# Kernel tuning notes

Hardware: AMD Instinct MI355X
Metric: run time of the kernel (lower is better)

Reference implementation:

```python
import math
import jax, jax.numpy as jnp
from jax import lax

D_MODEL = 2048
BATCH = 16
SEQ = 2048
DEPTH = 2

CHUNK = 64
EPS = 1e-6
NEG_INF = -1e30
ROPE_THETA = 500000.0

N_HEADS_A = 8
HEAD_DIM = 128
ROT_DIM = HEAD_DIM // 4
N_IDX_HEADS = 8
IDX_DIM = 64
IDX_ROT_DIM = IDX_DIM // 4
TOPK_MAX = 256
Q_BLOCK = 128
WIDTH_A = N_HEADS_A * HEAD_DIM

WIDTH_B = D_MODEL // 4
SSM_GROUP = 16
N_SSM_GROUPS = WIDTH_B // SSM_GROUP
SSM_STATE = 64

WIDTH_C = D_MODEL // 4
POOL_WINDOWS = (2, 4, 8, 16)
POOL_GROUP = WIDTH_C // 4

N_BRANCH = 3

D_FF = 5504
CONV_WIDTH = 3

Q_W = WIDTH_A
K_W = HEAD_DIM
V_W = HEAD_DIM
QI_W = N_IDX_HEADS * IDX_DIM
KI_W = IDX_DIM
WI_W = N_IDX_HEADS
U_W = WIDTH_B
P_W = WIDTH_C
IN_SPLITS = (Q_W, Q_W + K_W, Q_W + K_W + V_W, Q_W + K_W + V_W + QI_W,
             Q_W + K_W + V_W + QI_W + KI_W, Q_W + K_W + V_W + QI_W + KI_W + WI_W,
             Q_W + K_W + V_W + QI_W + KI_W + WI_W + U_W)
D_IN = Q_W + K_W + V_W + QI_W + KI_W + WI_W + U_W + P_W


def rms_norm(x, g):
    xf = x.astype(jnp.float32)
    y = xf * lax.rsqrt(jnp.mean(xf * xf, axis=-1, keepdims=True) + EPS)
    return (y * g.astype(jnp.float32)).astype(x.dtype)


def partial_rope(x, pos, rot_dim):
    half = rot_dim // 2
    inv_freq = ROPE_THETA ** (-jnp.arange(half, dtype=jnp.float32) * (2.0 / rot_dim))
    ang = pos.astype(jnp.float32)[..., None] * inv_freq
    cos = jnp.cos(ang)[:, :, None, :]
    sin = jnp.sin(ang)[:, :, None, :]
    xf = x.astype(jnp.float32)
    x1 = xf[..., :half]
    x2 = xf[..., half:rot_dim]
    out = jnp.concatenate([x1 * cos - x2 * sin, x2 * cos + x1 * sin, xf[..., rot_dim:]], axis=-1)
    return out.astype(x.dtype)


def dsa_attention(q, k, v, qi, ki, wi, n_topk):
    B, L, H, dh = q.shape
    nb = L // Q_BLOCK
    key_pos = jnp.arange(L)
    kf = k.astype(jnp.float32)
    vf = v.astype(jnp.float32)
    kif = ki.astype(jnp.float32)

    def block(args):
        bi, qb, qib, wib = args
        qpos = bi * Q_BLOCK + jnp.arange(Q_BLOCK)
        limit = (qpos // CHUNK + 1) * CHUNK
        admissible = key_pos[None, :] < limit[:, None]
        s = jnp.einsum('bqhd,bsd->bqhs', qib.astype(jnp.float32), kif) * (IDX_DIM ** -0.5)
        idx_score = jnp.einsum('bqhs,bqh->bqs', jax.nn.relu(s), wib.astype(jnp.float32))
        idx_score = jnp.where(admissible[None], idx_score, NEG_INF)
        top_val, top_idx = lax.top_k(idx_score, n_topk)
        valid = top_val > NEG_INF * 0.5
        kg = jax.vmap(lambda kk, ii: kk[ii])(kf, top_idx)
        vg = jax.vmap(lambda vv, ii: vv[ii])(vf, top_idx)
        logits = jnp.einsum('bqhd,bqkd->bqhk', qb.astype(jnp.float32), kg) * (dh ** -0.5)
        logits = jnp.where(valid[:, :, None, :], logits, NEG_INF)
        probs = jax.nn.softmax(logits, axis=-1)
        o = jnp.einsum('bqhk,bqkd->bqhd', probs, vg)
        return o.astype(q.dtype)

    qs = q.reshape(B, nb, Q_BLOCK, H, dh).transpose(1, 0, 2, 3, 4)
    qis = qi.reshape(B, nb, Q_BLOCK, N_IDX_HEADS, IDX_DIM).transpose(1, 0, 2, 3, 4)
    wis = wi.reshape(B, nb, Q_BLOCK, N_IDX_HEADS).transpose(1, 0, 2, 3)
    out = lax.map(block, (jnp.arange(nb), qs, qis, wis))
    return out.transpose(1, 0, 2, 3, 4).reshape(B, L, H * dh)


def s5_mixer(u, a_re, a_im, b_re, b_im, c_re, c_im, d_skip, log_dt, w_glu):
    B, L, _ = u.shape
    G, P, I = N_SSM_GROUPS, SSM_STATE, SSM_GROUP
    f32 = jnp.float32
    uf = u.astype(f32).reshape(B, L, G, I)
    lam = lax.complex(a_re.astype(f32), a_im.astype(f32))
    dt = jnp.exp(log_dt.astype(f32))[:, None]
    lam_bar = jnp.exp(lam * dt)
    b_bar = ((lam_bar - 1.0) / lam)[..., None] * lax.complex(b_re.astype(f32), b_im.astype(f32))
    bu = jnp.einsum('gpi,blgi->blgp', b_bar, uf.astype(jnp.complex64))
    a_elems = jnp.broadcast_to(lam_bar, (1, L, G, P))

    def combine(left, right):
        a_l, b_l = left
        a_r, b_r = right
        return a_r * a_l, a_r * b_l + b_r

    _, states = lax.associative_scan(combine, (a_elems, bu), axis=1)
    c_t = lax.complex(c_re.astype(f32), c_im.astype(f32))
    y = jnp.einsum('gip,blgp->blgi', c_t, states).real + d_skip.astype(f32).reshape(G, I) * uf
    y = jax.nn.gelu(y.reshape(B, L, WIDTH_B))
    y = y * jax.nn.sigmoid(y @ w_glu.astype(f32))
    return y.astype(u.dtype)


def pool_mixer(p, w_pool, pool_scale):
    B, L, _ = p.shape
    pf = p.astype(jnp.float32)
    cs = jnp.pad(jnp.cumsum(pf, axis=1), ((0, 0), (1, 0), (0, 0)))
    t1 = jnp.arange(1, L + 1, dtype=jnp.float32)
    outs = []
    for g, w in enumerate(POOL_WINDOWS):
        sl = slice(g * POOL_GROUP, (g + 1) * POOL_GROUP)
        upper = cs[:, 1:, sl]
        lower = jnp.pad(cs[:, :L + 1 - w, sl], ((0, 0), (w - 1, 0), (0, 0)))
        mean = (upper - lower) / jnp.minimum(t1, float(w))[None, :, None]
        outs.append(mean - pf[:, :, sl])
    pooled = jnp.stack(outs, axis=2)
    y = jnp.einsum('blgi,gio->blgo', pooled, w_pool.astype(jnp.float32)).reshape(B, L, WIDTH_C)
    return (y * pool_scale.astype(jnp.float32)).astype(p.dtype)


def hybrid_mixer(h, positions, n_topk, w_in, g_q, g_k, a_re, a_im, b_re, b_im, c_re, c_im,
                 d_skip, log_dt, w_glu, w_pool, pool_scale, p_a, p_b, p_c, w_gate, b_gate, w_out):
    B, L, _ = h.shape
    proj = h @ w_in
    q, k, v, qi, ki, wi, u, p = jnp.split(proj, IN_SPLITS, axis=-1)
    q = partial_rope(rms_norm(q.reshape(B, L, N_HEADS_A, HEAD_DIM), g_q), positions, ROT_DIM)
    k = partial_rope(rms_norm(k, g_k)[:, :, None, :], positions, ROT_DIM)[:, :, 0]
    qi = partial_rope(qi.reshape(B, L, N_IDX_HEADS, IDX_DIM), positions, IDX_ROT_DIM)
    ki = partial_rope(ki[:, :, None, :], positions, IDX_ROT_DIM)[:, :, 0]
    o_a = dsa_attention(q, k, v, qi, ki, wi * (N_IDX_HEADS ** -0.5), n_topk)
    o_b = s5_mixer(u, a_re, a_im, b_re, b_im, c_re, c_im, d_skip, log_dt, w_glu)
    o_c = pool_mixer(p, w_pool, pool_scale)
    merged = jax.nn.sigmoid(h @ w_gate[0] + b_gate[0]) * (o_a @ p_a)
    merged = merged + jax.nn.sigmoid(h @ w_gate[1] + b_gate[1]) * (o_b @ p_b)
    merged = merged + jax.nn.sigmoid(h @ w_gate[2] + b_gate[2]) * (o_c @ p_c)
    return merged @ w_out


def conv_ffn(h, w_up, conv_w, conv_b, w_down):
    L = h.shape[1]
    a, b = jnp.split(h @ w_up, 2, axis=-1)
    a_pad = jnp.pad(a, ((0, 0), (CONV_WIDTH - 1, 0), (0, 0)))
    a_conv = conv_b + a_pad[:, 0:L] * conv_w[0]
    for j in range(1, CONV_WIDTH):
        a_conv = a_conv + a_pad[:, j:j + L] * conv_w[j]
    return (jax.nn.silu(a_conv) * b) @ w_down


def setup_inputs(seed: int = 0) -> dict:
    key = jax.random.key(seed)
    ks = jax.random.split(key, 40)
    f32 = jnp.float32
    G, P, I = N_SSM_GROUPS, SSM_STATE, SSM_GROUP

    def nrm(k, shape, scale):
        return jax.random.normal(k, shape, f32) * scale

    x = nrm(ks[0], (BATCH, SEQ, D_MODEL), 1.0)
    c = nrm(ks[1], (BATCH, D_MODEL), 1.0)
    offsets = jax.random.randint(ks[2], (BATCH, 1), 0, 64) * CHUNK
    positions = (offsets + jnp.arange(SEQ, dtype=jnp.int32)[None, :]).astype(jnp.int32)
    return {
        "x": x,
        "c": c,
        "positions": positions,
        "w_ada": nrm(ks[3], (DEPTH, D_MODEL, 6 * D_MODEL), 0.5 * D_MODEL ** -0.5),
        "b_ada": nrm(ks[4], (DEPTH, 6 * D_MODEL), 0.02),
        "g_norm1": 1.0 + nrm(ks[5], (DEPTH, D_MODEL), 0.02),
        "g_norm2": 1.0 + nrm(ks[6], (DEPTH, D_MODEL), 0.02),
        "w_in": nrm(ks[7], (DEPTH, D_MODEL, D_IN), D_MODEL ** -0.5),
        "g_q": 1.0 + nrm(ks[8], (DEPTH, HEAD_DIM), 0.02),
        "g_k": 1.0 + nrm(ks[9], (DEPTH, HEAD_DIM), 0.02),
        "a_re": -0.5 * (1.0 + nrm(ks[10], (DEPTH, G, P), 0.01)),
        "a_im": math.pi * jnp.arange(P, dtype=f32)[None, None, :] + nrm(ks[11], (DEPTH, G, P), 0.01),
        "b_re": nrm(ks[12], (DEPTH, G, P, I), (2.0 * I) ** -0.5),
        "b_im": nrm(ks[13], (DEPTH, G, P, I), (2.0 * I) ** -0.5),
        "c_re": nrm(ks[14], (DEPTH, G, I, P), (2.0 * P) ** -0.5),
        "c_im": nrm(ks[15], (DEPTH, G, I, P), (2.0 * P) ** -0.5),
        "d_skip": nrm(ks[16], (DEPTH, WIDTH_B), 1.0),
        "log_dt": jax.random.uniform(ks[17], (DEPTH, G), f32, math.log(1e-3), math.log(1e-1)),
        "w_glu": nrm(ks[18], (DEPTH, WIDTH_B, WIDTH_B), WIDTH_B ** -0.5),
        "w_pool": nrm(ks[19], (DEPTH, 4, POOL_GROUP, POOL_GROUP), POOL_GROUP ** -0.5),
        "pool_scale": 1.0 + nrm(ks[20], (DEPTH, WIDTH_C), 0.02),
        "p_a": nrm(ks[21], (DEPTH, WIDTH_A, D_MODEL), WIDTH_A ** -0.5),
        "p_b": nrm(ks[22], (DEPTH, WIDTH_B, D_MODEL), WIDTH_B ** -0.5),
        "p_c": nrm(ks[23], (DEPTH, WIDTH_C, D_MODEL), WIDTH_C ** -0.5),
        "w_gate": nrm(ks[24], (DEPTH, N_BRANCH, D_MODEL, D_MODEL), D_MODEL ** -0.5),
        "b_gate": nrm(ks[25], (DEPTH, N_BRANCH, D_MODEL), 0.02),
        "w_out": nrm(ks[26], (DEPTH, D_MODEL, D_MODEL), D_MODEL ** -0.5),
        "w_up": nrm(ks[27], (DEPTH, D_MODEL, 2 * D_FF), D_MODEL ** -0.5),
        "conv_w": nrm(ks[28], (DEPTH, CONV_WIDTH, D_FF), CONV_WIDTH ** -0.5),
        "conv_b": nrm(ks[29], (DEPTH, D_FF), 0.02),
        "w_down": nrm(ks[30], (DEPTH, D_FF, D_MODEL), D_FF ** -0.5),
    }


def reference(x, c, positions, w_ada, b_ada, g_norm1, g_norm2, w_in, g_q, g_k, a_re, a_im,
              b_re, b_im, c_re, c_im, d_skip, log_dt, w_glu, w_pool, pool_scale, p_a, p_b, p_c,
              w_gate, b_gate, w_out, w_up, conv_w, conv_b, w_down):
    L = x.shape[1]
    n_topk = min(TOPK_MAX, L // 4)
    c_act = jax.nn.silu(c)
    for l in range(DEPTH):
        mod = c_act @ w_ada[l] + b_ada[l]
        sh1, sc1, gt1, sh2, sc2, gt2 = [m[:, None, :] for m in jnp.split(mod, 6, axis=-1)]
        h = rms_norm(x, g_norm1[l]) * (1.0 + sc1) + sh1
        mix = hybrid_mixer(h, positions, n_topk, w_in[l], g_q[l], g_k[l], a_re[l], a_im[l],
                           b_re[l], b_im[l], c_re[l], c_im[l], d_skip[l], log_dt[l], w_glu[l],
                           w_pool[l], pool_scale[l], p_a[l], p_b[l], p_c[l], w_gate[l],
                           b_gate[l], w_out[l])
        x = x + gt1 * mix
        h = rms_norm(x, g_norm2[l]) * (1.0 + sc2) + sh2
        x = x + gt2 * conv_ffn(h, w_up[l], conv_w[l], conv_b[l], w_down[l])
    return x
```

## Files before the change

kernel.hip:

```cpp
#include <hip/hip_runtime.h>
#include <hip/hip_cooperative_groups.h>
#include <cstdio>
#include <cstdint>
namespace cg = cooperative_groups;

#ifndef MK_PER_PHASE
#define MK_PER_PHASE 0
#endif

typedef unsigned short bf16_t;
typedef short bf16x8 __attribute__((ext_vector_type(8)));
typedef float f32x4 __attribute__((ext_vector_type(4)));
typedef float f32x2 __attribute__((ext_vector_type(2)));
typedef float f32x16 __attribute__((ext_vector_type(16)));
#define LAS __attribute__((address_space(3)))

constexpr int BATCH = 16, SEQ = 2048, DM = 2048, MROWS = BATCH * SEQ, DIN = 2888, DFF = 5504;
constexpr int N1 = 9216;
constexpr float EPS = 1e-6f;
constexpr int NPHASE = 21;

constexpr size_t MiB = 1u << 20;
constexpr size_t WS_MOD = 1 * MiB;
constexpr size_t WS_WI = 3 * MiB;
constexpr size_t WS_W = 4 * MiB;
constexpr size_t W_1CAT = WS_W, W_P = WS_W + 36 * MiB, W_OUT = WS_W + 44 * MiB, W_UP = WS_W + 52 * MiB, W_DOWN = WS_W + 95 * MiB,
                 W_GLU = WS_W + 116 * MiB + MiB / 2, W_POOL = WS_W + 117 * MiB;
constexpr size_t WS_R1 = 122 * MiB;
constexpr size_t WS_Y = WS_R1, WS_POOLED = WS_R1 + 32 * MiB;
constexpr size_t WS_R2 = 250 * MiB;
constexpr size_t WS_OCAT = 634 * MiB;
constexpr size_t WS_SA = WS_OCAT, WS_SB = WS_OCAT + 44 * MiB;
constexpr size_t WS_KN = 762 * MiB, WS_V = 770 * MiB, WS_QI = 778 * MiB, WS_KI = 810 * MiB, WS_U = 814 * MiB, WS_P = 846 * MiB, WS_END = 878 * MiB;
constexpr int LDS_BYTES = 147456;

__device__ __forceinline__ unsigned f2bf(float f) { unsigned u = __float_as_uint(f); return (u + 0x7fffu + ((u >> 16) & 1u)) >> 16; }
__device__ __forceinline__ unsigned pk2(float lo, float hi) { return f2bf(lo) | (f2bf(hi) << 16); }
__device__ __forceinline__ float bflo(unsigned u) { return __uint_as_float(u << 16); }
__device__ __forceinline__ float bfhi(unsigned u) { return __uint_as_float(u & 0xffff0000u); }
__device__ __forceinline__ float bf1(bf16_t b) { return __uint_as_float(((unsigned)b) << 16); }
__device__ __forceinline__ float sigmoidf_(float x) { return 1.f / (1.f + __expf(-x)); }
__device__ __forceinline__ float siluf_(float x) { return x / (1.f + __expf(-x)); }
__device__ __forceinline__ float gelu_tanh(float x) { const float z = 0.7978845608028654f * (x + 0.044715f * x * x * x); const float t = 1.f - 2.f / (1.f + __expf(2.f * z)); return 0.5f * x * (1.f + t); }
__device__ __forceinline__ uint4 pack8(f32x4 a, f32x4 b) { uint4 r; r.x = pk2(a[0], a[1]); r.y = pk2(a[2], a[3]); r.z = pk2(b[0], b[1]); r.w = pk2(b[2], b[3]); return r; }
__device__ __forceinline__ void unpack8(uint4 v, float* f) { f[0] = bflo(v.x); f[1] = bfhi(v.x); f[2] = bflo(v.y); f[3] = bfhi(v.y); f[4] = bflo(v.z); f[5] = bfhi(v.z); f[6] = bflo(v.w); f[7] = bfhi(v.w); }
#define LDS_FENCE() asm volatile("s_waitcnt lgkmcnt(0)" ::: "memory")
__device__ __forceinline__ int fresh_tid(int wv) { int l = (int)__builtin_amdgcn_mbcnt_hi(~0u, __builtin_amdgcn_mbcnt_lo(~0u, 0u)); asm volatile("" : "+v"(l)); return (wv << 6) | l; }

namespace pg8 {
constexpr int BM = 256, BK = 64, HALF = 128, HTB = HALF * BK * 2, STAGE_BYTES = 8 * HTB, NXCD = 8, WGM = 8;
__host__ __device__ __forceinline__ int lds_byte(int r, int c) { const int st = (r >> 4) * 2 + (c >> 5), rr = r & 15, cc = c & 31, ob = rr * 64 + cc * 2; return st * 1024 + (ob ^ (((ob >> 9) & 1) << 5)); }
__host__ __device__ __forceinline__ void stage_rc(int b, int& R, int& C) { const int st = b / 1024, sb = b % 1024, swz = sb ^ (((sb >> 9) & 1) << 5); R = (st >> 1) * 16 + swz / 64; C = (st & 1) * 32 + (swz % 64) / 2; }
__host__ __device__ __forceinline__ int perm32(int rho) { const int n = rho >> 4, i = rho & 15; return 8 * (i >> 2) + 4 * n + (i & 3); }
struct Unit { int pm, pn; };
struct Gemm { const bf16_t* A; const bf16_t* Bt; int M, N, K, lda, ldb; int asplit; size_t aoff; };
struct StaticOrder {
    int nM, nN, nwg, G, c;
// ... 75 lines not shown
        cur = nxt; cA = nA; cB = nB; ++ui;
    }
    PG8_WAIT_V(0);
    if (wr == 0) PG8_BAR;
    PG8_BAR;
#undef PG8_SA
#undef PG8_SB
#undef PG8_STAGE
#undef PG8_LDA
#undef PG8_LDB
#undef PG8_MMA
#undef PG8_WAIT_V
#undef PG8_WAIT_L
#undef PG8_BAR
#undef PG8_SCHED
#undef PG8_ZERO
}
}
using pg8::Unit;
typedef const f32x4 (&AccRef)[2][2][4][2];

struct Epi1 {
    static constexpr bool PERM = true, SEG = false;
    bf16_t *ocat, *kn, *vv, *qi, *ki, *u, *p, *gates; float* wi; const float* bgate;
    __device__ __forceinline__ void operator()(AccRef acc, const Unit& un, int wr, int wc, int fr, int fq) const {
        asm volatile("" : "+v"(fr), "+v"(fq));
        const int pn = un.pn, row0 = un.pm * 256 + wr * 64 + fr;
#pragma unroll
        for (int bj = 0; bj < 2; ++bj) {
            const int cit = bj * 128 + wc * 32 + 8 * fq;
            bf16_t* base; int ld; int mode = 0;
            if (pn < 4) { base = ocat + pn * 256 + cit; ld = 2048; }
            else if (pn == 4) { base = (bj == 0 ? kn : vv) + (cit & 127); ld = 128; }
            else if (pn < 7) { base = qi + (pn - 5) * 256 + cit; ld = 512; }
            else if (pn == 7) { base = ki + cit; ld = 64; mode = (cit < 64) ? 0 : ((cit == 64) ? 2 : 3); }
            else if (pn < 10) { base = u + (pn - 8) * 256 + cit; ld = 512; }
            else if (pn < 12) { base = p + (pn - 10) * 256 + cit; ld = 512; }
            else { base = gates; ld = 0; mode = 1; }
            f32x4 b0 = {0.f, 0.f, 0.f, 0.f}, b1 = {0.f, 0.f, 0.f, 0.f};
            if (mode == 1) { b0 = *(const f32x4*)(bgate + (pn - 12) * 256 + cit); b1 = *(const f32x4*)(bgate + (pn - 12) * 256 + cit + 4); }
#pragma unroll
            for (int ai = 0; ai < 2; ++ai)
#pragma unroll
                for (int m = 0; m < 4; ++m) {
                    const size_t row = (size_t)(row0 + ai * 128 + m * 16);
                    f32x4 v0 = acc[ai][bj][m][0], v1 = acc[ai][bj][m][1];
                    if (mode == 1) {
#pragma unroll
                        for (int e = 0; e < 4; ++e) { v0[e] = sigmoidf_(v0[e] + b0[e]); v1[e] = sigmoidf_(v1[e] + b1[e]); }
                    }
                    if (mode == 2) {
                        const float s = 0.35355339059327373f * 0.125f;
                        *(f32x4*)(wi + row * 8) = v0 * s; *(f32x4*)(wi + row * 8 + 4) = v1 * s;
                    } else if (mode == 1) {
                        uint2 q;
                        q.x = (unsigned)(v0[0] * 255.f + 0.5f) | ((unsigned)(v0[1] * 255.f + 0.5f) << 8) | ((unsigned)(v0[2] * 255.f + 0.5f) << 16) | ((unsigned)(v0[3] * 255.f + 0.5f) << 24);
                        q.y = (unsigned)(v1[0] * 255.f + 0.5f) | ((unsigned)(v1[1] * 255.f + 0.5f) << 8) | ((unsigned)(v1[2] * 255.f + 0.5f) << 16) | ((unsigned)(v1[3] * 255.f + 0.5f) << 24);
                        *(uint2*)((unsigned char*)gates + row * 6144 + (pn - 12) * 256 + cit) = q;
                    } else if (mode != 3) {
                        *(uint4*)(base + row * ld) = pack8(v0, v1);
                    }

                }
        }
    }
};
struct EpiGluPool {
    static constexpr bool PERM = true, SEG = false;
    const bf16_t* y; const float* scale; bf16_t* ocat;
    __device__ __forceinline__ void operator()(AccRef acc, const Unit& un, int wr, int wc, int fr, int fq) const {
        asm volatile("" : "+v"(fr), "+v"(fq));
        const int row0 = un.pm * 256 + wr * 64 + fr; const bool glu = un.pn < 2;
#pragma unroll
        for (int bj = 0; bj < 2; ++bj) { const int col = (un.pn & 1) * 256 + bj * 128 + wc * 32 + 8 * fq;
            f32x4 s0 = {0.f, 0.f, 0.f, 0.f}, s1 = {0.f, 0.f, 0.f, 0.f};
            if (!glu) { s0 = *(const f32x4*)(scale + col); s1 = *(const f32x4*)(scale + col + 4); }
#pragma unroll
            for (int ai = 0; ai < 2; ++ai) {
                uint4 yq[4];
                if (glu) {
#pragma unroll
                    for (int m = 0; m < 4; ++m) yq[m] = *(const uint4*)(y + (size_t)(row0 + ai * 128 + m * 16) * 512 + col); }
#pragma unroll
                for (int m = 0; m < 4; ++m) { const size_t row = (size_t)(row0 + ai * 128 + m * 16);
                    f32x4 v0 = acc[ai][bj][m][0], v1 = acc[ai][bj][m][1];
                    if (glu) { float yv[8]; unpack8(yq[m], yv);
#pragma unroll
// ... 15 lines not shown
                uint2 gq[4]; uint4 pq[4];
#pragma unroll
                for (int m = 0; m < 4; ++m) { const size_t row = (size_t)(row0 + ai * 128 + m * 16);
                    gq[m] = *(const uint2*)((const unsigned char*)gates + row * 6144 + seg * 2048 + col);
                    if (seg > 0) pq[m] = *(const uint4*)(merged + row * 2048 + col); else pq[m] = make_uint4(0u, 0u, 0u, 0u); }
#pragma unroll
                for (int m = 0; m < 4; ++m) { const size_t row = (size_t)(row0 + ai * 128 + m * 16);
                    float gv[8], pv[8]; unpack8(pq[m], pv);
#pragma unroll
                    for (int e = 0; e < 4; ++e) { gv[e] = (float)((gq[m].x >> (8 * e)) & 0xffu) * (1.f / 255.f); gv[4 + e] = (float)((gq[m].y >> (8 * e)) & 0xffu) * (1.f / 255.f); }
                    f32x4 v0 = acc[ai][bj][m][0], v1 = acc[ai][bj][m][1];
#pragma unroll
                    for (int e = 0; e < 4; ++e) { v0[e] = pv[e] + gv[e] * v0[e]; v1[e] = pv[4 + e] + gv[4 + e] * v1[e]; }
                    *(uint4*)(merged + row * 2048 + col) = pack8(v0, v1); } } }
    }
};
struct EpiRes {
    static constexpr bool PERM = false, SEG = false;
    const float* xin; float* out; const float* gt;
    __device__ __forceinline__ void operator()(AccRef acc, const Unit& un, int wr, int wc, int fr, int fq) const {
        asm volatile("" : "+v"(fr), "+v"(fq));
        const int row0 = un.pm * 256 + wr * 64 + fr; const float* g = gt + (size_t)(un.pm >> 3) * 12288;
#pragma unroll
        for (int bj = 0; bj < 2; ++bj)
#pragma unroll
            for (int n = 0; n < 2; ++n) { const int col = un.pn * 256 + bj * 128 + wc * 32 + 16 * n + 4 * fq;
                const f32x4 gv = *(const f32x4*)(g + col);
                f32x4 xv[2][4];
#pragma unroll
                for (int ai = 0; ai < 2; ++ai)
#pragma unroll
                    for (int m = 0; m < 4; ++m) xv[ai][m] = *(const f32x4*)(xin + (size_t)(row0 + ai * 128 + m * 16) * 2048 + col);
#pragma unroll
                for (int ai = 0; ai < 2; ++ai)
#pragma unroll
                    for (int m = 0; m < 4; ++m) *(f32x4*)(out + (size_t)(row0 + ai * 128 + m * 16) * 2048 + col) = xv[ai][m] + gv * acc[ai][bj][m][n]; }
    }
};
struct EpiUp {
    static constexpr bool PERM = true, SEG = false;
    bf16_t* act; float* SA; float* SB; const float* cw; const float* cb;
    __device__ __forceinline__ void operator()(AccRef acc, const Unit& un, int wr, int wc, int fr, int fq) const {
        asm volatile("" : "+v"(fr), "+v"(fq));
        const int lg = fq << 4;
        const int src1 = lg | ((fr + 15) & 15), src2 = lg | ((fr + 14) & 15);
#pragma unroll
        for (int n = 0; n < 2; ++n) {
            const int ch0 = un.pn * 128 + wc * 32 + 8 * fq + 4 * n;
            const f32x4 w0 = *(const f32x4*)(cw + ch0), w1 = *(const f32x4*)(cw + DFF + ch0), w2 = *(const f32x4*)(cw + 2 * DFF + ch0), bb = *(const f32x4*)(cb + ch0);
#pragma unroll
            for (int ai = 0; ai < 2; ++ai) {
                const int rowb = un.pm * 256 + ai * 128 + wr * 64; const int blk = rowb >> 6;
#pragma unroll
                for (int m = 0; m < 4; ++m) {
                    f32x4 res;
#pragma unroll
                    for (int e = 0; e < 4; ++e) {
                        const float cur = acc[ai][0][m][n][e];
                        const float prv = (m > 0) ? acc[ai][0][m > 0 ? m - 1 : 0][n][e] : 0.f;
                        const float p1 = __shfl((fr + 1 >= 16) ? prv : cur, src1);
                        const float p2 = __shfl((fr + 2 >= 16) ? prv : cur, src2);
                        const float cv = bb[e] + w0[e] * p2 + w1[e] * p1 + w2[e] * cur;
                        res[e] = siluf_(cv) * acc[ai][1][m][n][e];
                    }
                    const size_t row = (size_t)(rowb + m * 16 + fr);
                    if (m == 0 && fr < 2) {
                        *(f32x4*)(SA + ((size_t)(blk * 4 + 2 + fr)) * DFF + ch0) = acc[ai][0][0][n];
                        *(f32x4*)(SB + ((size_t)(blk * 2 + fr)) * DFF + ch0) = acc[ai][1][0][n];
                    } else {
                        uint2 o; o.x = pk2(res[0], res[1]); o.y = pk2(res[2], res[3]);
                        *(uint2*)(act + row * DFF + ch0) = o;
                    }
                    if (m == 3 && fr >= 14) *(f32x4*)(SA + ((size_t)(blk * 4 + (fr - 14))) * DFF + ch0) = acc[ai][0][3][n];

                }
            }
        }
    }
};

struct Args { const float* in[31]; float* out; unsigned char* ws; int ph_lo, ph_hi; };
enum { I_X = 0, I_C, I_POS, I_WADA, I_BADA, I_GN1, I_GN2, I_WIN, I_GQ, I_GK, I_ARE, I_AIM, I_BRE, I_BIM, I_CRE, I_CIM, I_DSKIP, I_LOGDT, I_WGLU, I_WPOOL, I_PSCALE, I_PA, I_PB, I_PC, I_WGATE, I_BGATE, I_WOUT, I_WUP, I_CONVW, I_CONVB, I_WDOWN };

__device__ __forceinline__ float wave_sum(float v) {
#pragma unroll
    for (int o = 32; o > 0; o >>= 1) v += __shfl_xor(v, o);
    return v;
}

__device__ __forceinline__ void phase_ada(const Args& a, unsigned char* lds, const int WV) {
    const int TI = fresh_tid(WV);
    const int tid = TI;
    float* cact = (float*)lds;
    float* mod = (float*)(a.ws + WS_MOD);
    for (int w = blockIdx.x; w < 256; w += gridDim.x) {
        for (int i = tid; i < 16 * 2048; i += 512) { const int b = i >> 11, k = i & 2047; const float v = a.in[I_C][i]; cact[k * 16 + b] = siluf_(v); }
        __syncthreads();
        const int l = w >> 7, n0 = (w & 127) * 96;
// ... 17 lines not shown
                        for (int j = 0; j < 4; ++j) acc[q * 4 + e][j] += cv[e] * wv[j]; }
            }
        }
        __syncthreads();
        float* part = (float*)lds;
        if (tid < 384) {
#pragma unroll
            for (int b = 0; b < 16; ++b)
#pragma unroll
                for (int j = 0; j < 4; ++j) part[(ks * 16 + b) * 96 + cg4 * 4 + j] = acc[b][j];
        }
        __syncthreads();
        for (int o = tid; o < 1536; o += 512) { const int b = o / 96, cc = o % 96; float s = 0.f;
#pragma unroll
            for (int k2 = 0; k2 < 16; ++k2) s += part[(k2 * 16 + b) * 96 + cc];
            mod[((size_t)l * 16 + b) * 12288 + n0 + cc] = s + a.in[I_BADA][l * 12288 + n0 + cc]; }
        __syncthreads();
    }
}

struct CvtJob { const float* src; bf16_t* dst; int ldS, cbase, cend, kbase, ldD, mode, r0, cs0, kd0; };
__device__ __forceinline__ CvtJob cvt_decode(const Args& a, int l, int t) {
    unsigned char* ws = a.ws; CvtJob J; int ncols, nkt, idx; J.mode = 0; J.r0 = 0; J.kd0 = 0; J.cs0 = 0;
    if (t < 960) { idx = t; J.src = a.in[I_WIN] + (size_t)l * DM * DIN; J.ldS = DIN; ncols = 1864; nkt = 32; J.dst = (bf16_t*)(ws + W_1CAT); J.ldD = 2048; }
    else if (t < 1472) { idx = t - 960; J.src = a.in[I_WIN] + (size_t)l * DM * DIN; J.ldS = DIN; J.cs0 = 1864; ncols = 1024; nkt = 32; J.dst = (bf16_t*)(ws + W_1CAT); J.ldD = 2048; J.r0 = 2048; }
    else if (t < 4544) { idx = t - 1472; const int gi = idx >> 10; idx &= 1023; J.src = a.in[I_WGATE] + ((size_t)l * 3 + gi) * DM * DM; J.ldS = DM; ncols = 2048; nkt = 32; J.dst = (bf16_t*)(ws + W_1CAT); J.ldD = 2048; J.r0 = 3072 + 2048 * gi; }
    else if (t < 5056) { idx = t - 4544; J.src = a.in[I_PA] + (size_t)l * 1024 * DM; J.ldS = DM; ncols = 2048; nkt = 16; J.dst = (bf16_t*)(ws + W_P); J.ldD = 2048; }
    else if (t < 5312) { idx = t - 5056; J.src = a.in[I_PB] + (size_t)l * 512 * DM; J.ldS = DM; ncols = 2048; nkt = 8; J.dst = (bf16_t*)(ws + W_P); J.ldD = 2048; J.kd0 = 1024; }
    else if (t < 5568) { idx = t - 5312; J.src = a.in[I_PC] + (size_t)l * 512 * DM; J.ldS = DM; ncols = 2048; nkt = 8; J.dst = (bf16_t*)(ws + W_P); J.ldD = 2048; J.kd0 = 1536; }
    else if (t < 6592) { idx = t - 5568; J.src = a.in[I_WOUT] + (size_t)l * DM * DM; J.ldS = DM; ncols = 2048; nkt = 32; J.dst = (bf16_t*)(ws + W_OUT); J.ldD = 2048; }
    else if (t < 12096) { idx = t - 6592; J.src = a.in[I_WUP] + (size_t)l * DM * 2 * DFF; J.ldS = 2 * DFF; ncols = 2 * DFF; nkt = 32; J.dst = (bf16_t*)(ws + W_UP); J.ldD = 2048; J.mode = 1; }
    else if (t < 14848) { idx = t - 12096; J.src = a.in[I_WDOWN] + (size_t)l * DFF * DM; J.ldS = DM; ncols = 2048; nkt = 86; J.dst = (bf16_t*)(ws + W_DOWN); J.ldD = DFF; }
    else { idx = t - 14848; J.src = a.in[I_WGLU] + (size_t)l * 512 * 512; J.ldS = 512; ncols = 512; nkt = 8; J.dst = (bf16_t*)(ws + W_GLU); J.ldD = 512; }
    const int tn = idx / nkt, tk = idx - tn * nkt;
    J.cbase = J.cs0 + tn * 64; J.cend = J.cs0 + ncols; J.kbase = tk * 64; return J;
}
__device__ __forceinline__ void phase_cvt(const Args& a, int l, unsigned char* lds, const int WV) {
    const int TI = fresh_tid(WV);
    float* T = (float*)lds;
    const int tid = TI, ty = tid >> 4, tx = tid & 15;
    for (int t4 = blockIdx.x * 4; t4 < 14912; t4 += gridDim.x * 4) {
        f32x4 v[4][2];
#pragma unroll
        for (int q = 0; q < 4; ++q) { const CvtJob J = cvt_decode(a, l, t4 + q);
#pragma unroll
            for (int ps = 0; ps < 2; ++ps) { const int k = ty + ps * 32, c = J.cbase + tx * 4;
                v[q][ps] = (f32x4){0.f, 0.f, 0.f, 0.f};
                if (c < J.cend) v[q][ps] = *(const f32x4*)(J.src + (size_t)(J.kbase + k) * J.ldS + c); } }
#pragma unroll
        for (int q = 0; q < 4; ++q)
#pragma unroll
            for (int ps = 0; ps < 2; ++ps) { float* tp = T + q * (64 * 65) + (ty + ps * 32) * 65 + tx * 4; tp[0] = v[q][ps][0]; tp[1] = v[q][ps][1]; tp[2] = v[q][ps][2]; tp[3] = v[q][ps][3]; }
        __syncthreads();
#pragma unroll
        for (int q = 0; q < 4; ++q) { const CvtJob J = cvt_decode(a, l, t4 + q);
            const int n = tid >> 3, kq = tid & 7, c = J.cbase + n;
            if (c < J.cend) {
                float f[8];
#pragma unroll
                for (int j = 0; j < 8; ++j) f[j] = T[q * (64 * 65) + (kq * 8 + j) * 65 + n];
                int row;
                if (J.mode == 0) row = J.r0 + (c - J.cs0);
                else { const int bj = c >= DFF ? 1 : 0, ch = c - bj * DFF; row = (ch >> 7) * 256 + bj * 128 + (ch & 127); }
                uint4 o; o.x = pk2(f[0], f[1]); o.y = pk2(f[2], f[3]); o.z = pk2(f[4], f[5]); o.w = pk2(f[6], f[7]);
                *(uint4*)(J.dst + (size_t)row * J.ldD + J.kd0 + J.kbase + kq * 8) = o;
            } }
        __syncthreads();
    }
    bf16_t* wp = (bf16_t*)(a.ws + W_POOL); const float* wsrc = a.in[I_WPOOL] + (size_t)l * 4 * 128 * 128;
    for (int i = blockIdx.x * 512 + TI; i < 512 * 512; i += gridDim.x * 512) { const int n = i >> 9, k = i & 511, g = n >> 7;
        const float v = ((k >> 7) == g) ? wsrc[(g * 128 + (k & 127)) * 128 + (n & 127)] : 0.f; wp[i] = (bf16_t)f2bf(v); }
}

__device__ __forceinline__ void phase_norm(const float* xin, const float* g, const float* modl, int shoff, int scoff, bf16_t* out, const int WV) {
    const int TI = fresh_tid(WV);
    const int lane = TI & 63, wave = TI >> 6;
    for (int r = blockIdx.x * 8 + wave; r < MROWS; r += gridDim.x * 8) {
        const f32x4* xp = (const f32x4*)(xin + (size_t)r * DM); f32x4 v[8]; float ssq = 0.f;
#pragma unroll
        for (int j = 0; j < 8; ++j) { v[j] = xp[j * 64 + lane]; ssq += v[j][0] * v[j][0] + v[j][1] * v[j][1] + v[j][2] * v[j][2] + v[j][3] * v[j][3]; }
        ssq = wave_sum(ssq);
        const float rinv = rsqrtf(ssq * (1.f / DM) + EPS);
        const float* mb = modl + (size_t)(r >> 11) * 12288;
#pragma unroll
        for (int j = 0; j < 8; ++j) { const int col = j * 256 + lane * 4;
// ... 358 lines not shown
    }
}

__device__ __forceinline__ void run_phase(const Args& a, int ph, unsigned char* lds, const int WV, const bool dummy) {
    unsigned char* ws = a.ws;
    LAS unsigned char* ldsl = (LAS unsigned char*)lds;
    const int G = gridDim.x, bx = blockIdx.x;
#ifndef DBG_NOADA
    if (ph == 0) { phase_ada(a, lds, WV); return; }
#else
    if (ph == 0) return;
#endif
    const int l = (ph - 1) / 10, sp = (ph - 1) % 10;
    const float* modl = (const float*)(ws + WS_MOD) + (size_t)l * 16 * 12288;
    const float* xin = (l == 0) ? a.in[I_X] : a.out;
#ifdef DBG_SP
    if (sp != DBG_SP) return;
#endif
    switch (sp) {
    case 0: phase_cvt(a, l, lds, WV); phase_norm(xin, a.in[I_GN1] + l * DM, modl, 0, 2048, (bf16_t*)(ws + WS_R1), WV); break;
    case 1: {
        pg8::Gemm g{(const bf16_t*)(ws + WS_R1), (const bf16_t*)(ws + W_1CAT), MROWS, N1, DM, DM, DM, 1 << 30, 0}; pg8::StaticOrder S; S.init(MROWS, N1, G, bx);
        Epi1 E{(bf16_t*)(ws + WS_OCAT), (bf16_t*)(ws + WS_KN), (bf16_t*)(ws + WS_V), (bf16_t*)(ws + WS_QI), (bf16_t*)(ws + WS_KI), (bf16_t*)(ws + WS_U), (bf16_t*)(ws + WS_P), (bf16_t*)(ws + WS_R2),
               (float*)(ws + WS_WI), a.in[I_BGATE] + (size_t)l * 3 * DM};
        pg8::gemm_phase<Epi1, pg8::StaticOrder>(ldsl, g, S, E, WV); } break;
    case 2:
        if (!dummy) phase_post(a, l, lds, WV);
        __syncthreads();
        for (int u = bx; u < 512; u += G) s5_unit(a, l, u >> 5, u & 31, lds, WV);
        for (int u = bx; u < 512; u += G) pool_unit(a, u >> 5, u & 31, lds, WV);
        break;
    case 3: {
#ifndef DBG_NO_DSA
#ifdef DSA_PROBE
        for (int rep = 0; rep < 2; ++rep) { const bool dm = (rep == 0); const int parts = dm ? (DSA_PROBE) : 15;
#else
        { const bool dm = dummy; const int parts = 15;
#endif
            for (int u = bx; u < 2048; u += G) { const int w = u & 255, i = u >> 8, b = w & 15, s = w >> 4; const int tq = (i & 1) ? (i * 16 + 15 - s) : (i * 16 + s);
                dsa_unit(a, b, tq, lds, WV, dm ? (bf16_t*)(ws + WS_R1 + 64 * MiB) : (bf16_t*)(ws + WS_OCAT), dm ? 1024 : 2048, parts); }
        }
        __syncthreads();
#endif
#ifndef DBG_DSA_ONLY
        { pg8::Gemm g{(const bf16_t*)(ws + WS_Y), (const bf16_t*)(ws + W_GLU), MROWS, 1024, 512, 512, 512, 2, WS_POOLED - WS_Y}; pg8::StaticOrder S; S.init(MROWS, 1024, G, bx);
          EpiGluPool E{(const bf16_t*)(ws + WS_Y), a.in[I_PSCALE] + l * 512, (bf16_t*)(ws + WS_OCAT)}; pg8::gemm_phase<EpiGluPool, pg8::StaticOrder>(ldsl, g, S, E, WV); }
#endif
        } break;
    case 4: {
        pg8::Gemm g{(const bf16_t*)(ws + WS_OCAT), (const bf16_t*)(ws + W_P), MROWS, DM, DM, DM, DM, 1 << 30, 0}; pg8::StaticOrder S; S.init(MROWS, DM, G, bx);
        EpiMerge E{(const bf16_t*)(ws + WS_R2), (bf16_t*)(ws + WS_R1)}; pg8::gemm_phase<EpiMerge, pg8::StaticOrder>(ldsl, g, S, E, WV); } break;
    case 5: {
        pg8::Gemm g{(const bf16_t*)(ws + WS_R1), (const bf16_t*)(ws + W_OUT), MROWS, DM, DM, DM, DM, 1 << 30, 0}; pg8::StaticOrder S; S.init(MROWS, DM, G, bx);
        EpiRes E{xin, dummy ? (float*)(ws + WS_OCAT) : a.out, modl + 4096}; pg8::gemm_phase<EpiRes, pg8::StaticOrder>(ldsl, g, S, E, WV); } break;
    case 6: phase_norm(a.out, a.in[I_GN2] + l * DM, modl, 6144, 8192, (bf16_t*)(ws + WS_R1), WV); break;
    case 7: {
        pg8::Gemm g{(const bf16_t*)(ws + WS_R1), (const bf16_t*)(ws + W_UP), MROWS, 2 * DFF, DM, DM, DM, 1 << 30, 0}; pg8::StaticOrder S; S.init(MROWS, 2 * DFF, G, bx);
        EpiUp E{(bf16_t*)(ws + WS_R2), (float*)(ws + WS_SA), (float*)(ws + WS_SB), a.in[I_CONVW] + (size_t)l * 3 * DFF, a.in[I_CONVB] + (size_t)l * DFF};
        pg8::gemm_phase<EpiUp, pg8::StaticOrder>(ldsl, g, S, E, WV); } break;
    case 8: phase_fix(a, l, WV); break;
    case 9: {
        pg8::Gemm g{(const bf16_t*)(ws + WS_R2), (const bf16_t*)(ws + W_DOWN), MROWS, DM, DFF, DFF, DFF, 1 << 30, 0}; pg8::StaticOrder S; S.init(MROWS, DM, G, bx);
        EpiRes E{a.out, dummy ? (float*)(ws + WS_OCAT) : a.out, modl + 10240}; pg8::gemm_phase<EpiRes, pg8::StaticOrder>(ldsl, g, S, E, WV); } break;
    }
}

__device__ __forceinline__ void grid_bar(unsigned* ctr, unsigned target, int wave_id) {
    asm volatile("s_waitcnt vmcnt(0) lgkmcnt(0)" ::: "memory");
    __syncthreads();
    if (wave_id == 0) {
        const int l = (int)__builtin_amdgcn_mbcnt_hi(~0u, __builtin_amdgcn_mbcnt_lo(~0u, 0u));
        if (l == 0) {
            __builtin_amdgcn_fence(__ATOMIC_RELEASE, "agent");
            asm volatile("s_waitcnt vmcnt(0)" ::: "memory");
            (void)__hip_atomic_fetch_add(ctr, 1u, __ATOMIC_RELAXED, __HIP_MEMORY_SCOPE_AGENT);
            unsigned sp = 0u;
            while (__hip_atomic_load(ctr, __ATOMIC_RELAXED, __HIP_MEMORY_SCOPE_AGENT) < target) { __builtin_amdgcn_s_sleep(1); if (++sp > (1u << 22)) break; }
            __builtin_amdgcn_fence(__ATOMIC_ACQUIRE, "agent");
            asm volatile("s_waitcnt vmcnt(0)" ::: "memory");
        }
    }
// ... 60 lines not shown
```

Measured before the change: 11.18 ms.

## Stage GEMM epilogue stores through LDS for coalesced full-row writes

The Epi1 and EpiUp epilogues now write each wave's accumulator fragments into a per-wave LDS staging area and read them back transposed, so global stores become contiguous 16-byte row segments instead of scattered 8-byte pieces. To make each wave's output columns contiguous, the in-projection weight conversion permutes rows within each 256-column tile (new mode 2). EpiRes regroups its loads so all residual reads are issued before the stores. The change adds 8 KB of LDS per block and extra LDS round trips and fences in the epilogue, which could cost occupancy or add latency.

```diff
diff --git a/kernel.hip b/kernel.hip
--- a/kernel.hip
+++ b/kernel.hip
@@ -13,6 +13,8 @@
 typedef float f32x4 __attribute__((ext_vector_type(4)));
 typedef float f32x2 __attribute__((ext_vector_type(2)));
 typedef float f32x16 __attribute__((ext_vector_type(16)));
+typedef unsigned u32x4 __attribute__((ext_vector_type(4)));
+typedef unsigned u32x2 __attribute__((ext_vector_type(2)));
 #define LAS __attribute__((address_space(3)))
 
 constexpr int BATCH = 16, SEQ = 2048, DM = 2048, MROWS = BATCH * SEQ, DIN = 2888, DFF = 5504;
@@ -32,7 +34,7 @@
 constexpr size_t WS_OCAT = 634 * MiB;
 constexpr size_t WS_SA = WS_OCAT, WS_SB = WS_OCAT + 44 * MiB;
 constexpr size_t WS_KN = 762 * MiB, WS_V = 770 * MiB, WS_QI = 778 * MiB, WS_KI = 810 * MiB, WS_U = 814 * MiB, WS_P = 846 * MiB, WS_END = 878 * MiB;
-constexpr int LDS_BYTES = 147456;
+constexpr int LDS_BYTES = 155648;
 
 __device__ __forceinline__ unsigned f2bf(float f) { unsigned u = __float_as_uint(f); return (u + 0x7fffu + ((u >> 16) & 1u)) >> 16; }
 __device__ __forceinline__ unsigned pk2(float lo, float hi) { return f2bf(lo) | (f2bf(hi) << 16); }
@@ -154,47 +156,67 @@
 
 struct Epi1 {
     static constexpr bool PERM = true, SEG = false;
-    bf16_t *ocat, *kn, *vv, *qi, *ki, *u, *p, *gates; float* wi; const float* bgate;
+    bf16_t *ocat, *kn, *vv, *qi, *ki, *u, *p, *gates; float* wi; const float* bgate; LAS unsigned char* stg;
     __device__ __forceinline__ void operator()(AccRef acc, const Unit& un, int wr, int wc, int fr, int fq) const {
         asm volatile("" : "+v"(fr), "+v"(fq));
-        const int pn = un.pn, row0 = un.pm * 256 + wr * 64 + fr;
-#pragma unroll
-        for (int bj = 0; bj < 2; ++bj) {
-            const int cit = bj * 128 + wc * 32 + 8 * fq;
-            bf16_t* base; int ld; int mode = 0;
-            if (pn < 4) { base = ocat + pn * 256 + cit; ld = 2048; }
-            else if (pn == 4) { base = (bj == 0 ? kn : vv) + (cit & 127); ld = 128; }
-            else if (pn < 7) { base = qi + (pn - 5) * 256 + cit; ld = 512; }
-            else if (pn == 7) { base = ki + cit; ld = 64; mode = (cit < 64) ? 0 : ((cit == 64) ? 2 : 3); }
-            else if (pn < 10) { base = u + (pn - 8) * 256 + cit; ld = 512; }
-            else if (pn < 12) { base = p + (pn - 10) * 256 + cit; ld = 512; }
-            else { base = gates; ld = 0; mode = 1; }
-            f32x4 b0 = {0.f, 0.f, 0.f, 0.f}, b1 = {0.f, 0.f, 0.f, 0.f};
-            if (mode == 1) { b0 = *(const f32x4*)(bgate + (pn - 12) * 256 + cit); b1 = *(const f32x4*)(bgate + (pn - 12) * 256 + cit + 4); }
+        const int pn = un.pn, rowb = un.pm * 256 + wr * 64, lane = fq * 16 + fr;
+        LAS unsigned char* sb = stg + (wr * 4 + wc) * 2304;
+        if (pn == 7 && wc >= 1) {
+            if (wc == 1 && fq == 0) {
+                const float s = 0.35355339059327373f * 0.125f;
+#pragma unroll
+                for (int ai = 0; ai < 2; ++ai)
+#pragma unroll
+                    for (int m = 0; m < 4; ++m) { const size_t row = (size_t)(rowb + ai * 128 + m * 16 + fr);
+                        *(f32x4*)(wi + row * 8) = acc[ai][0][m][0] * s; *(f32x4*)(wi + row * 8 + 4) = acc[ai][0][m][1] * s; }
+            }
+            return;
+        }
+        if (pn >= 12) {
+            const int c0 = (pn - 12) * 256 + 64 * wc;
+            f32x4 bz[2][2];
+#pragma unroll
+            for (int bj = 0; bj < 2; ++bj) { bz[bj][0] = *(const f32x4*)(bgate + c0 + 32 * bj + 8 * fq); bz[bj][1] = *(const f32x4*)(bgate + c0 + 32 * bj + 8 * fq + 4); }
+            unsigned char* gb = (unsigned char*)gates + c0;
 #pragma unroll
             for (int ai = 0; ai < 2; ++ai)
 #pragma unroll
                 for (int m = 0; m < 4; ++m) {
-                    const size_t row = (size_t)(row0 + ai * 128 + m * 16);
-                    f32x4 v0 = acc[ai][bj][m][0], v1 = acc[ai][bj][m][1];
-                    if (mode == 1) {
-#pragma unroll
-                        for (int e = 0; e < 4; ++e) { v0[e] = sigmoidf_(v0[e] + b0[e]); v1[e] = sigmoidf_(v1[e] + b1[e]); }
-                    }
-                    if (mode == 2) {
-                        const float s = 0.35355339059327373f * 0.125f;
-                        *(f32x4*)(wi + row * 8) = v0 * s; *(f32x4*)(wi + row * 8 + 4) = v1 * s;
-                    } else if (mode == 1) {
-                        uint2 q;
-                        q.x = (unsigned)(v0[0] * 255.f + 0.5f) | ((unsigned)(v0[1] * 255.f + 0.5f) << 8) | ((unsigned)(v0[2] * 255.f + 0.5f) << 16) | ((unsigned)(v0[3] * 255.f + 0.5f) << 24);
-                        q.y = (unsigned)(v1[0] * 255.f + 0.5f) | ((unsigned)(v1[1] * 255.f + 0.5f) << 8) | ((unsigned)(v1[2] * 255.f + 0.5f) << 16) | ((unsigned)(v1[3] * 255.f + 0.5f) << 24);
-                        *(uint2*)((unsigned char*)gates + row * 6144 + (pn - 12) * 256 + cit) = q;
-                    } else if (mode != 3) {
-                        *(uint4*)(base + row * ld) = pack8(v0, v1);
-                    }
-
+#pragma unroll
+                    for (int bj = 0; bj < 2; ++bj) { uint2 q; unsigned w[2];
+#pragma unroll
+                        for (int n = 0; n < 2; ++n) { unsigned t = 0u;
+#pragma unroll
+                            for (int e = 0; e < 4; ++e) t |= (unsigned)(sigmoidf_(acc[ai][bj][m][n][e] + bz[bj][n][e]) * 255.f + 0.5f) << (8 * e);
+                            w[n] = t; }
+                        q.x = w[0]; q.y = w[1];
+                        *(LAS u32x2*)(sb + fr * 80 + 32 * bj + 8 * fq) = (u32x2){q.x, q.y}; }
+                    LDS_FENCE();
+                    { const int r = lane >> 2, sg = lane & 3; const u32x4 v = *(const LAS u32x4*)(sb + r * 80 + sg * 16);
+                      *(u32x4*)(gb + (size_t)(rowb + ai * 128 + m * 16 + r) * 6144 + sg * 16) = v; }
+                    LDS_FENCE();
                 }
-        }
+            return;
+        }
+        bf16_t* base; int ld;
+        if (pn < 4) { base = ocat + pn * 256 + 64 * wc; ld = 2048; }
+        else if (pn == 4) { base = (wc < 2 ? kn : vv) + 64 * (wc & 1); ld = 128; }
+        else if (pn < 7) { base = qi + (pn - 5) * 256 + 64 * wc; ld = 512; }
+        else if (pn == 7) { base = ki; ld = 64; }
+        else if (pn < 10) { base = u + (pn - 8) * 256 + 64 * wc; ld = 512; }
+        else { base = p + (pn - 10) * 256 + 64 * wc; ld = 512; }
+#pragma unroll
+        for (int ai = 0; ai < 2; ++ai)
+#pragma unroll
+            for (int m = 0; m < 4; ++m) {
+#pragma unroll
+                for (int bj = 0; bj < 2; ++bj) { const uint4 pk_ = pack8(acc[ai][bj][m][0], acc[ai][bj][m][1]); *(LAS u32x4*)(sb + fr * 144 + 64 * bj + 16 * fq) = (u32x4){pk_.x, pk_.y, pk_.z, pk_.w}; }
+                LDS_FENCE();
+#pragma unroll
+                for (int h = 0; h < 2; ++h) { const int r = h * 8 + (lane >> 3), sg = lane & 7; const u32x4 v = *(const LAS u32x4*)(sb + r * 144 + sg * 16);
+                    *(u32x4*)(base + (size_t)(rowb + ai * 128 + m * 16 + r) * ld + sg * 8) = v; }
+                LDS_FENCE();
+            }
     }
 };
 struct EpiGluPool {
@@ -256,58 +278,64 @@
         asm volatile("" : "+v"(fr), "+v"(fq));
         const int row0 = un.pm * 256 + wr * 64 + fr; const float* g = gt + (size_t)(un.pm >> 3) * 12288;
 #pragma unroll
-        for (int bj = 0; bj < 2; ++bj)
-#pragma unroll
-            for (int n = 0; n < 2; ++n) { const int col = un.pn * 256 + bj * 128 + wc * 32 + 16 * n + 4 * fq;
-                const f32x4 gv = *(const f32x4*)(g + col);
-                f32x4 xv[2][4];
+        for (int bj = 0; bj < 2; ++bj) { const int col = un.pn * 256 + bj * 128 + wc * 32 + 4 * fq;
+            f32x4 gv[2], xv[2][2][4];
+#pragma unroll
+            for (int n = 0; n < 2; ++n) gv[n] = *(const f32x4*)(g + col + 16 * n);
+#pragma unroll
+            for (int n = 0; n < 2; ++n)
 #pragma unroll
                 for (int ai = 0; ai < 2; ++ai)
 #pragma unroll
-                    for (int m = 0; m < 4; ++m) xv[ai][m] = *(const f32x4*)(xin + (size_t)(row0 + ai * 128 + m * 16) * 2048 + col);
+                    for (int m = 0; m < 4; ++m) xv[n][ai][m] = *(const f32x4*)(xin + (size_t)(row0 + ai * 128 + m * 16) * 2048 + col + 16 * n);
+#pragma unroll
+            for (int n = 0; n < 2; ++n)
 #pragma unroll
                 for (int ai = 0; ai < 2; ++ai)
 #pragma unroll
-                    for (int m = 0; m < 4; ++m) *(f32x4*)(out + (size_t)(row0 + ai * 128 + m * 16) * 2048 + col) = xv[ai][m] + gv * acc[ai][bj][m][n]; }
+                    for (int m = 0; m < 4; ++m) *(f32x4*)(out + (size_t)(row0 + ai * 128 + m * 16) * 2048 + col + 16 * n) = xv[n][ai][m] + gv[n] * acc[ai][bj][m][n]; }
     }
 };
 struct EpiUp {
     static constexpr bool PERM = true, SEG = false;
-    bf16_t* act; float* SA; float* SB; const float* cw; const float* cb;
+    bf16_t* act; float* SA; float* SB; const float* cw; const float* cb; LAS unsigned char* stg;
     __device__ __forceinline__ void operator()(AccRef acc, const Unit& un, int wr, int wc, int fr, int fq) const {
         asm volatile("" : "+v"(fr), "+v"(fq));
-        const int lg = fq << 4;
+        const int lg = fq << 4, lane = lg | fr;
         const int src1 = lg | ((fr + 15) & 15), src2 = lg | ((fr + 14) & 15);
-#pragma unroll
-        for (int n = 0; n < 2; ++n) {
-            const int ch0 = un.pn * 128 + wc * 32 + 8 * fq + 4 * n;
-            const f32x4 w0 = *(const f32x4*)(cw + ch0), w1 = *(const f32x4*)(cw + DFF + ch0), w2 = *(const f32x4*)(cw + 2 * DFF + ch0), bb = *(const f32x4*)(cb + ch0);
-#pragma unroll
-            for (int ai = 0; ai < 2; ++ai) {
-                const int rowb = un.pm * 256 + ai * 128 + wr * 64; const int blk = rowb >> 6;
-#pragma unroll
-                for (int m = 0; m < 4; ++m) {
-                    f32x4 res;
+        const int ch0 = un.pn * 128 + wc * 32 + 8 * fq;
+        LAS unsigned char* sb = stg + (wr * 4 + wc) * 2304;
+        f32x4 w0[2], w1[2], w2[2], bb[2];
+#pragma unroll
+        for (int n = 0; n < 2; ++n) { w0[n] = *(const f32x4*)(cw + ch0 + 4 * n); w1[n] = *(const f32x4*)(cw + DFF + ch0 + 4 * n); w2[n] = *(const f32x4*)(cw + 2 * DFF + ch0 + 4 * n); bb[n] = *(const f32x4*)(cb + ch0 + 4 * n); }
+#pragma unroll
+        for (int ai = 0; ai < 2; ++ai) {
+            const int rowb = un.pm * 256 + ai * 128 + wr * 64; const int blk = rowb >> 6;
+#pragma unroll
+            for (int m = 0; m < 4; ++m) {
+                f32x4 res[2];
+#pragma unroll
+                for (int n = 0; n < 2; ++n)
 #pragma unroll
                     for (int e = 0; e < 4; ++e) {
                         const float cur = acc[ai][0][m][n][e];
                         const float prv = (m > 0) ? acc[ai][0][m > 0 ? m - 1 : 0][n][e] : 0.f;
                         const float p1 = __shfl((fr + 1 >= 16) ? prv : cur, src1);
                         const float p2 = __shfl((fr + 2 >= 16) ? prv : cur, src2);
-                        const float cv = bb[e] + w0[e] * p2 + w1[e] * p1 + w2[e] * cur;
-                        res[e] = siluf_(cv) * acc[ai][1][m][n][e];
+                        const float cv = bb[n][e] + w0[n][e] * p2 + w1[n][e] * p1 + w2[n][e] * cur;
+                        res[n][e] = siluf_(cv) * acc[ai][1][m][n][e];
                     }
-                    const size_t row = (size_t)(rowb + m * 16 + fr);
-                    if (m == 0 && fr < 2) {
-                        *(f32x4*)(SA + ((size_t)(blk * 4 + 2 + fr)) * DFF + ch0) = acc[ai][0][0][n];
-                        *(f32x4*)(SB + ((size_t)(blk * 2 + fr)) * DFF + ch0) = acc[ai][1][0][n];
-                    } else {
-                        uint2 o; o.x = pk2(res[0], res[1]); o.y = pk2(res[2], res[3]);
-                        *(uint2*)(act + row * DFF + ch0) = o;
-                    }
-                    if (m == 3 && fr >= 14) *(f32x4*)(SA + ((size_t)(blk * 4 + (fr - 14))) * DFF + ch0) = acc[ai][0][3][n];
-
+                if (m == 0 && fr < 2) {
+                    float* sa = SA + ((size_t)(blk * 4 + 2 + fr)) * DFF + ch0; float* sbp = SB + ((size_t)(blk * 2 + fr)) * DFF + ch0;
+                    *(f32x4*)sa = acc[ai][0][0][0]; *(f32x4*)(sa + 4) = acc[ai][0][0][1];
+                    *(f32x4*)sbp = acc[ai][1][0][0]; *(f32x4*)(sbp + 4) = acc[ai][1][0][1];
                 }
+                if (m == 3 && fr >= 14) { float* sa = SA + ((size_t)(blk * 4 + (fr - 14))) * DFF + ch0; *(f32x4*)sa = acc[ai][0][3][0]; *(f32x4*)(sa + 4) = acc[ai][0][3][1]; }
+                { const uint4 pk_ = pack8(res[0], res[1]); *(LAS u32x4*)(sb + fr * 80 + 16 * fq) = (u32x4){pk_.x, pk_.y, pk_.z, pk_.w}; }
+                LDS_FENCE();
+                { const int r = lane >> 2, sg = lane & 3; const u32x4 v = *(const LAS u32x4*)(sb + r * 80 + sg * 16);
+                  if (!(m == 0 && r < 2)) *(u32x4*)(act + (size_t)(rowb + m * 16 + r) * DFF + un.pn * 128 + wc * 32 + sg * 8) = v; }
+                LDS_FENCE();
             }
         }
     }
@@ -371,9 +399,9 @@
 struct CvtJob { const float* src; bf16_t* dst; int ldS, cbase, cend, kbase, ldD, mode, r0, cs0, kd0; };
 __device__ __forceinline__ CvtJob cvt_decode(const Args& a, int l, int t) {
     unsigned char* ws = a.ws; CvtJob J; int ncols, nkt, idx; J.mode = 0; J.r0 = 0; J.kd0 = 0; J.cs0 = 0;
-    if (t < 960) { idx = t; J.src = a.in[I_WIN] + (size_t)l * DM * DIN; J.ldS = DIN; ncols = 1864; nkt = 32; J.dst = (bf16_t*)(ws + W_1CAT); J.ldD = 2048; }
-    else if (t < 1472) { idx = t - 960; J.src = a.in[I_WIN] + (size_t)l * DM * DIN; J.ldS = DIN; J.cs0 = 1864; ncols = 1024; nkt = 32; J.dst = (bf16_t*)(ws + W_1CAT); J.ldD = 2048; J.r0 = 2048; }
-    else if (t < 4544) { idx = t - 1472; const int gi = idx >> 10; idx &= 1023; J.src = a.in[I_WGATE] + ((size_t)l * 3 + gi) * DM * DM; J.ldS = DM; ncols = 2048; nkt = 32; J.dst = (bf16_t*)(ws + W_1CAT); J.ldD = 2048; J.r0 = 3072 + 2048 * gi; }
+    if (t < 960) { idx = t; J.src = a.in[I_WIN] + (size_t)l * DM * DIN; J.ldS = DIN; ncols = 1864; nkt = 32; J.dst = (bf16_t*)(ws + W_1CAT); J.ldD = 2048; J.mode = 2; }
+    else if (t < 1472) { idx = t - 960; J.src = a.in[I_WIN] + (size_t)l * DM * DIN; J.ldS = DIN; J.cs0 = 1864; ncols = 1024; nkt = 32; J.dst = (bf16_t*)(ws + W_1CAT); J.ldD = 2048; J.r0 = 2048; J.mode = 2; }
+    else if (t < 4544) { idx = t - 1472; const int gi = idx >> 10; idx &= 1023; J.src = a.in[I_WGATE] + ((size_t)l * 3 + gi) * DM * DM; J.ldS = DM; ncols = 2048; nkt = 32; J.dst = (bf16_t*)(ws + W_1CAT); J.ldD = 2048; J.r0 = 3072 + 2048 * gi; J.mode = 2; }
     else if (t < 5056) { idx = t - 4544; J.src = a.in[I_PA] + (size_t)l * 1024 * DM; J.ldS = DM; ncols = 2048; nkt = 16; J.dst = (bf16_t*)(ws + W_P); J.ldD = 2048; }
     else if (t < 5312) { idx = t - 5056; J.src = a.in[I_PB] + (size_t)l * 512 * DM; J.ldS = DM; ncols = 2048; nkt = 8; J.dst = (bf16_t*)(ws + W_P); J.ldD = 2048; J.kd0 = 1024; }
     else if (t < 5568) { idx = t - 5312; J.src = a.in[I_PC] + (size_t)l * 512 * DM; J.ldS = DM; ncols = 2048; nkt = 8; J.dst = (bf16_t*)(ws + W_P); J.ldD = 2048; J.kd0 = 1536; }
@@ -410,6 +438,7 @@
                 for (int j = 0; j < 8; ++j) f[j] = T[q * (64 * 65) + (kq * 8 + j) * 65 + n];
                 int row;
                 if (J.mode == 0) row = J.r0 + (c - J.cs0);
+                else if (J.mode == 2) { const int r_ = J.r0 + (c - J.cs0), ct = r_ & 255; row = (r_ & ~255) | (((ct >> 5) & 1) << 7) | ((ct >> 6) << 5) | (ct & 31); }
                 else { const int bj = c >= DFF ? 1 : 0, ch = c - bj * DFF; row = (ch >> 7) * 256 + bj * 128 + (ch & 127); }
                 uint4 o; o.x = pk2(f[0], f[1]); o.y = pk2(f[2], f[3]); o.z = pk2(f[4], f[5]); o.w = pk2(f[6], f[7]);
                 *(uint4*)(J.dst + (size_t)row * J.ldD + J.kd0 + J.kbase + kq * 8) = o;
@@ -814,7 +843,7 @@
     case 1: {
         pg8::Gemm g{(const bf16_t*)(ws + WS_R1), (const bf16_t*)(ws + W_1CAT), MROWS, N1, DM, DM, DM, 1 << 30, 0}; pg8::StaticOrder S; S.init(MROWS, N1, G, bx);
         Epi1 E{(bf16_t*)(ws + WS_OCAT), (bf16_t*)(ws + WS_KN), (bf16_t*)(ws + WS_V), (bf16_t*)(ws + WS_QI), (bf16_t*)(ws + WS_KI), (bf16_t*)(ws + WS_U), (bf16_t*)(ws + WS_P), (bf16_t*)(ws + WS_R2),
-               (float*)(ws + WS_WI), a.in[I_BGATE] + (size_t)l * 3 * DM};
+               (float*)(ws + WS_WI), a.in[I_BGATE] + (size_t)l * 3 * DM, ldsl + 131072};
         pg8::gemm_phase<Epi1, pg8::StaticOrder>(ldsl, g, S, E, WV); } break;
     case 2:
         if (!dummy) phase_post(a, l, lds, WV);
@@ -848,7 +877,7 @@
     case 6: phase_norm(a.out, a.in[I_GN2] + l * DM, modl, 6144, 8192, (bf16_t*)(ws + WS_R1), WV); break;
     case 7: {
         pg8::Gemm g{(const bf16_t*)(ws + WS_R1), (const bf16_t*)(ws + W_UP), MROWS, 2 * DFF, DM, DM, DM, 1 << 30, 0}; pg8::StaticOrder S; S.init(MROWS, 2 * DFF, G, bx);
-        EpiUp E{(bf16_t*)(ws + WS_R2), (float*)(ws + WS_SA), (float*)(ws + WS_SB), a.in[I_CONVW] + (size_t)l * 3 * DFF, a.in[I_CONVB] + (size_t)l * DFF};
+        EpiUp E{(bf16_t*)(ws + WS_R2), (float*)(ws + WS_SA), (float*)(ws + WS_SB), a.in[I_CONVW] + (size_t)l * 3 * DFF, a.in[I_CONVB] + (size_t)l * DFF, ldsl + 131072};
         pg8::gemm_phase<EpiUp, pg8::StaticOrder>(ldsl, g, S, E, WV); } break;
     case 8: phase_fix(a, l, WV); break;
     case 9: {
```

New measurement: 11.00 ms. About the same (-1.7%).
